# Performance work log

Hardware: AMD Instinct MI355X
Metric: run time of the kernel (lower is better)

The kernel has to match this reference:

```python
import math
import jax
import jax.numpy as jnp
from jax import lax

D_MODEL = 1024
BATCH = 16
SEQ = 2048
DEPTH = 4
DEC_BATCH = 2
DEC_SEQ = 8192

ATTN_HEADS = 8
ATTN_KV_HEADS = 2
HEAD_DIM = 64
ATTN_Q_WIDTH = ATTN_HEADS * HEAD_DIM
ATTN_KV_WIDTH = ATTN_KV_HEADS * HEAD_DIM
WINDOW = 128
ATTN_BLOCK = 128
NUM_BUCKETS = 32
MAX_DISTANCE = 128

GMLP_WIDTH = 512
GMLP_GROUPS = 4
GMLP_CHUNK = 128

SSD_INNER = 1024
SSD_HEAD_DIM = 64
SSD_HEADS = SSD_INNER // SSD_HEAD_DIM
SSD_GROUPS = 2
SSD_STATE = 128
SSD_CONV = 3
SSD_CHUNK = 128
SSD_XBC = SSD_INNER + 2 * SSD_GROUPS * SSD_STATE
N_DIR = 2

N_BRANCH = 3
FF_DIM = 4 * D_MODEL
EPS = 1e-6
NEG_INF = -1e30

IN_WIDTHS = (ATTN_Q_WIDTH, ATTN_KV_WIDTH, ATTN_KV_WIDTH, GMLP_WIDTH, GMLP_WIDTH,
             SSD_INNER, SSD_XBC, N_DIR * SSD_HEADS, N_BRANCH * D_MODEL)
IN_PROJ = sum(IN_WIDTHS)


def _split_points(widths):
    pts, acc = [], 0
    for w in widths[:-1]:
        acc += w
        pts.append(acc)
    return pts


def rms_f32(x, g):
    xf = x.astype(jnp.float32)
    return xf * lax.rsqrt(jnp.mean(xf * xf, axis=-1, keepdims=True) + EPS) * g.astype(jnp.float32)


def rms_norm(x, g):
    return rms_f32(x, g).astype(x.dtype)


def t5_bucket(rel):
    nb = NUM_BUCKETS // 2
    max_exact = nb // 2
    ret = jnp.where(rel > 0, nb, 0)
    n = jnp.abs(rel)
    n_safe = jnp.maximum(n, 1).astype(jnp.float32)
    large = max_exact + (jnp.log(n_safe / max_exact) / math.log(MAX_DISTANCE / max_exact)
                         * (nb - max_exact)).astype(jnp.int32)
    large = jnp.minimum(large, nb - 1)
    return ret + jnp.where(n < max_exact, n, large)


def window_attention(q, k, v, q_g, k_g, sink, rel_bias):
    b, s, _ = q.shape
    nb = s // ATTN_BLOCK
    grp = ATTN_HEADS // ATTN_KV_HEADS
    blk = ATTN_BLOCK
    qn = rms_f32(q.reshape(b, s, ATTN_HEADS, HEAD_DIM), q_g) * (HEAD_DIM ** -0.5)
    qn = qn.reshape(b, nb, blk, ATTN_KV_HEADS, grp, HEAD_DIM)
    kn = rms_f32(k.reshape(b, s, ATTN_KV_HEADS, HEAD_DIM), k_g)
    vv = v.reshape(b, s, ATTN_KV_HEADS, HEAD_DIM).astype(jnp.float32)

    def windows(t):
        tp = jnp.pad(t, ((0, 0), (blk, blk), (0, 0), (0, 0)))
        tb = tp.reshape(b, nb + 2, blk, ATTN_KV_HEADS, HEAD_DIM)
        return jnp.concatenate([tb[:, :-2], tb[:, 1:-1], tb[:, 2:]], axis=2)

    kw = windows(kn)
    vw = windows(vv)
    scores = jnp.einsum('bnqhgd,bnkhd->bnhgqk', qn, kw)
    qi = jnp.arange(blk)[:, None]
    ki = jnp.arange(3 * blk)[None, :]
    rel = ki - blk - qi
    bias = rel_bias[t5_bucket(rel)].astype(jnp.float32)
    bias = bias.transpose(2, 0, 1).reshape(ATTN_KV_HEADS, grp, blk, 3 * blk)
    key_pos = jnp.arange(nb)[:, None] * blk - blk + ki
    mask = (jnp.abs(rel) <= WINDOW)[None] & ((key_pos >= 0) & (key_pos < s))[:, None, :]
    scores = jnp.where(mask[None, :, None, None], scores + bias, NEG_INF)
    snk = sink.astype(jnp.float32).reshape(ATTN_KV_HEADS, grp)[None, None, :, :, None, None]
    m = jnp.maximum(jnp.max(scores, axis=-1, keepdims=True), snk)
    pr = jnp.exp(scores - m)
    denom = jnp.sum(pr, axis=-1, keepdims=True) + jnp.exp(snk - m)
    out = jnp.einsum('bnhgqk,bnkhd->bnqhgd', pr / denom, vw)
    return out.reshape(b, s, ATTN_Q_WIDTH)


def spatial_gating(u, v, ln_g, ln_b, w_s, b_s):
    b, s, _ = u.shape
    u = jax.nn.gelu(u)
    vf = jax.nn.gelu(v).astype(jnp.float32)
    mu = jnp.mean(vf, axis=-1, keepdims=True)
    var = jnp.mean(jnp.square(vf - mu), axis=-1, keepdims=True)
    vn = ((vf - mu) * lax.rsqrt(var + EPS) * ln_g.astype(jnp.float32) + ln_b.astype(jnp.float32)).astype(u.dtype)
    vn = vn.reshape(b, s // GMLP_CHUNK, GMLP_CHUNK, GMLP_GROUPS, GMLP_WIDTH // GMLP_GROUPS)
    sv = jnp.einsum('gts,bcsge->bctge', w_s, vn) + b_s.T[:, :, None]
    return u * sv.reshape(b, s, GMLP_WIDTH)


def ssd_chunked(x, dt, a, bm, cm):
    b, s, h, p = x.shape
    g = bm.shape[2]
    j = h // g
    nc = s // SSD_CHUNK
    L = SSD_CHUNK
    xdt = (x.astype(jnp.float32) * dt[..., None]).reshape(b, nc, L, g, j, p)
    acum = jnp.cumsum((dt * a).reshape(b, nc, L, g, j), axis=2)
    bc = bm.reshape(b, nc, L, g, SSD_STATE)
    cc = cm.reshape(b, nc, L, g, SSD_STATE)
    seg = acum[:, :, :, None] - acum[:, :, None, :]
    tri = jnp.tril(jnp.ones((L, L), dtype=bool))
    decay = jnp.exp(jnp.where(tri[:, :, None, None], seg, -jnp.inf))
    cb = jnp.einsum('bclgn,bcsgn->bclsg', cc, bc)
    y_diag = jnp.einsum('bclsg,bclsgj,bcsgjp->bclgjp', cb, decay, xdt)
    decay_to_end = jnp.exp(acum[:, :, -1:] - acum)
    states = jnp.einsum('bclgn,bclgj,bclgjp->bcgjpn', bc, decay_to_end, xdt)
    chunk_decay = jnp.exp(acum[:, :, -1])

    def step(carry, inp):
        st, dec = inp
        return carry * dec[..., None, None] + st, carry

    init = jnp.zeros((b, g, j, p, SSD_STATE), dtype=states.dtype)
    _, prev = lax.scan(step, init, (jnp.swapaxes(states, 0, 1), jnp.swapaxes(chunk_decay, 0, 1)))
    prev = jnp.swapaxes(prev, 0, 1)
    y_off = jnp.einsum('bclgn,bcgjpn,bclgj->bclgjp', cc, prev, jnp.exp(acum))
    return (y_diag + y_off).reshape(b, s, h, p)


def ssd_branch(z, xbc, dt_raw, conv_w, conv_b, dt_bias, a_log, d_skip, norm_g):
    b, s, _ = xbc.shape
    pad = SSD_CONV // 2
    xp = jnp.pad(xbc, ((0, 0), (pad, pad), (0, 0)))
    conv = conv_b + xp[:, 0:s] * conv_w[0]
    for i in range(1, SSD_CONV):
        conv = conv + xp[:, i:i + s] * conv_w[i]
    xbc = jax.nn.silu(conv)
    xs, bm, cm = jnp.split(xbc, [SSD_INNER, SSD_INNER + SSD_GROUPS * SSD_STATE], axis=-1)
    xs = xs.reshape(b, s, SSD_HEADS, SSD_HEAD_DIM)
    bm = bm.reshape(b, s, SSD_GROUPS, SSD_STATE)
    cm = cm.reshape(b, s, SSD_GROUPS, SSD_STATE)
    dt = jax.nn.softplus(dt_raw.astype(jnp.float32).reshape(b, s, N_DIR, SSD_HEADS) + dt_bias.astype(jnp.float32))
    a = -jnp.exp(a_log.astype(jnp.float32))
    y_fwd = ssd_chunked(xs, dt[:, :, 0], a[0], bm, cm)
    flip = lambda t: jnp.flip(t, axis=1)
    y_bwd = flip(ssd_chunked(flip(xs), flip(dt[:, :, 1]), a[1], flip(bm), flip(cm)))
    y = y_fwd + y_bwd + d_skip.astype(jnp.float32)[:, None] * xs.astype(jnp.float32)
    y = y.reshape(b, s, SSD_INNER) * jax.nn.silu(z.astype(jnp.float32))
    yn = rms_f32(y.reshape(b, s, SSD_GROUPS, SSD_INNER // SSD_GROUPS), norm_g.reshape(SSD_GROUPS, -1))
    return yn.reshape(b, s, SSD_INNER).astype(z.dtype)


def encoder_layer(x, rel_bias, p):
    b, s, _ = x.shape
    xn = rms_norm(x, p['norm_mix_g'])
    proj = xn @ p['w_in']
    q, k, v, gu, gv, z, xbc, dt_raw, gates = jnp.split(proj, _split_points(IN_WIDTHS), axis=-1)
    y_a = window_attention(q, k, v, p['q_norm_g'], p['k_norm_g'], p['attn_sink'], rel_bias).astype(x.dtype)
    y_b = spatial_gating(gu, gv, p['gmlp_ln_g'], p['gmlp_ln_b'], p['w_spatial'], p['b_spatial'])
    y_c = ssd_branch(z, xbc, dt_raw, p['conv_w'], p['conv_b'], p['dt_bias'], p['a_log'], p['d_skip'], p['ssd_norm_g'])
    gt = jax.nn.sigmoid(gates.astype(jnp.float32)).astype(x.dtype).reshape(b, s, N_BRANCH, D_MODEL)
    merged = (gt[:, :, 0] * (y_a @ p['w_up_attn'])
              + gt[:, :, 1] * (y_b @ p['w_up_gmlp'])
              + gt[:, :, 2] * (y_c @ p['w_up_ssd']))
    h = x + merged @ p['w_out']
    hn = rms_norm(h, p['norm_ff_g'])
    ff = jnp.square(jax.nn.relu(hn @ p['w_ff1'])) @ p['w_ff2']
    return h + ff


def setup_inputs(seed: int = 0) -> dict:
    key = jax.random.key(seed)
    ks = jax.random.split(key, 32)
    f32 = jnp.float32

    def nrm(k, shape, scale):
        return jax.random.normal(k, shape, f32) * scale

    def gain(k, shape):
        return 1.0 + 0.05 * jax.random.normal(k, shape, f32)

    dt0 = jnp.exp(jax.random.uniform(ks[15], (DEPTH, N_DIR, SSD_HEADS), f32, math.log(1e-3), math.log(1e-1)))
    return {
        'x_prompt': nrm(ks[0], (BATCH, SEQ, D_MODEL), 1.0),
        'x_sample': nrm(ks[1], (DEC_BATCH, DEC_SEQ, D_MODEL), 1.0),
        'rel_bias': nrm(ks[2], (NUM_BUCKETS, ATTN_HEADS), 0.5),
        'norm_mix_g': gain(ks[3], (DEPTH, D_MODEL)),
        'w_in': nrm(ks[4], (DEPTH, D_MODEL, IN_PROJ), D_MODEL ** -0.5),
        'q_norm_g': gain(ks[5], (DEPTH, HEAD_DIM)),
        'k_norm_g': gain(ks[6], (DEPTH, HEAD_DIM)),
        'attn_sink': nrm(ks[7], (DEPTH, ATTN_HEADS), 1.0),
        'gmlp_ln_g': gain(ks[8], (DEPTH, GMLP_WIDTH)),
        'gmlp_ln_b': nrm(ks[9], (DEPTH, GMLP_WIDTH), 0.02),
        'w_spatial': nrm(ks[10], (DEPTH, GMLP_GROUPS, GMLP_CHUNK, GMLP_CHUNK), GMLP_CHUNK ** -0.5),
        'b_spatial': gain(ks[11], (DEPTH, GMLP_GROUPS, GMLP_CHUNK)),
        'conv_w': nrm(ks[12], (DEPTH, SSD_CONV, SSD_XBC), SSD_CONV ** -0.5),
        'conv_b': nrm(ks[13], (DEPTH, SSD_XBC), 0.02),
        'dt_bias': dt0 + jnp.log(-jnp.expm1(-dt0)),
        'a_log': jnp.log(jax.random.uniform(ks[14], (DEPTH, N_DIR, SSD_HEADS), f32, 1.0, 16.0)),
        'd_skip': gain(ks[16], (DEPTH, SSD_HEADS)),
        'ssd_norm_g': gain(ks[17], (DEPTH, SSD_INNER)),
        'w_up_attn': nrm(ks[18], (DEPTH, ATTN_Q_WIDTH, D_MODEL), ATTN_Q_WIDTH ** -0.5),
        'w_up_gmlp': nrm(ks[19], (DEPTH, GMLP_WIDTH, D_MODEL), GMLP_WIDTH ** -0.5),
        'w_up_ssd': nrm(ks[20], (DEPTH, SSD_INNER, D_MODEL), SSD_INNER ** -0.5),
        'w_out': nrm(ks[21], (DEPTH, D_MODEL, D_MODEL), D_MODEL ** -0.5),
        'norm_ff_g': gain(ks[22], (DEPTH, D_MODEL)),
        'w_ff1': nrm(ks[23], (DEPTH, D_MODEL, FF_DIM), D_MODEL ** -0.5),
        'w_ff2': nrm(ks[24], (DEPTH, FF_DIM, D_MODEL), FF_DIM ** -0.5),
    }


def reference(x_prompt, x_sample, rel_bias, norm_mix_g, w_in, q_norm_g, k_norm_g, attn_sink,
              gmlp_ln_g, gmlp_ln_b, w_spatial, b_spatial, conv_w, conv_b, dt_bias, a_log, d_skip,
              ssd_norm_g, w_up_attn, w_up_gmlp, w_up_ssd, w_out, norm_ff_g, w_ff1, w_ff2):
    y_prompt = x_prompt
    y_sample = x_sample
    for l in range(DEPTH):
        p = {
            'norm_mix_g': norm_mix_g[l], 'w_in': w_in[l],
            'q_norm_g': q_norm_g[l], 'k_norm_g': k_norm_g[l], 'attn_sink': attn_sink[l],
            'gmlp_ln_g': gmlp_ln_g[l], 'gmlp_ln_b': gmlp_ln_b[l],
            'w_spatial': w_spatial[l], 'b_spatial': b_spatial[l],
            'conv_w': conv_w[l], 'conv_b': conv_b[l], 'dt_bias': dt_bias[l], 'a_log': a_log[l],
            'd_skip': d_skip[l], 'ssd_norm_g': ssd_norm_g[l],
# ... rest of the reference not shown
```

## Files before the change

### kernel.hip

```cpp
#include <hip/hip_runtime.h>
#include <hip/hip_fp16.h>
#include <hip/hip_cooperative_groups.h>
#include <type_traits>
namespace cg = cooperative_groups;

#ifndef MULTI_LAUNCH
#define MULTI_LAUNCH 0
#endif

typedef _Float16 h16;
using h16x8 = __attribute__((ext_vector_type(8))) _Float16;
using h16x4 = __attribute__((ext_vector_type(4))) _Float16;
using h16x2 = __attribute__((ext_vector_type(2))) _Float16;
using f32x4 = __attribute__((ext_vector_type(4))) float;

constexpr int LDP = 7456, TG = 16384, NLAYER = 4, LDH = 4160;
constexpr int CQ = 0, CK = 512, CV = 640, CGU = 768, CGV = 1280, CZ = 1792, CX = 2816, CDT = 4352, CG = 4384;
constexpr float EPS = 1e-6f;
constexpr long O_WIN = 0, O_UPA = 7456L * 1024, O_UPB = O_UPA + 524288, O_UPC = O_UPB + 524288, O_WOUT = O_UPC + 1048576,
               O_FF1 = O_WOUT + 1048576, O_FF2 = O_FF1 + 4194304, O_WSP = O_FF2 + 1024L * LDH, WL = O_WSP + 65536;
constexpr int SHM_GEMM = 131072, SHM_TOTAL = 163840, SHM_TAB = 162816;
constexpr int NSTEPS = 1 + 3 * 32;

#define PFIELDS(X)                                                                                                         \
  X(0, const float*, x_prompt) X(1, const float*, x_sample) X(2, const float*, rel_bias) X(3, const float*, norm_mix_g)    \
  X(4, const float*, w_in) X(5, const float*, q_norm_g) X(6, const float*, k_norm_g) X(7, const float*, attn_sink)         \
  X(8, const float*, gmlp_ln_g) X(9, const float*, gmlp_ln_b) X(10, const float*, w_spatial) X(11, const float*, b_spatial) \
  X(12, const float*, conv_w) X(13, const float*, conv_b) X(14, const float*, dt_bias) X(15, const float*, a_log)          \
  X(16, const float*, d_skip) X(17, const float*, ssd_norm_g) X(18, const float*, w_up_attn) X(19, const float*, w_up_gmlp) \
  X(20, const float*, w_up_ssd) X(21, const float*, w_out) X(22, const float*, norm_ff_g) X(23, const float*, w_ff1)       \
  X(24, const float*, w_ff2) X(25, float*, out) X(26, h16*, wt) X(27, h16*, proj) X(28, h16*, bufA) X(29, h16*, bufB)      \
  X(30, h16*, st) X(31, float*, rssX) X(32, float*, rssH) X(33, float*, dtbuf) X(34, float*, dec) X(35, float*, ssq) X(36, unsigned*, bar)
struct Params {
#define X(i, T, n) T n;
  PFIELDS(X)
#undef X
  int step_lo, step_hi;
};

__device__ __forceinline__ float wave_sum(float v) {
#pragma unroll
  for (int o = 32; o > 0; o >>= 1) v += __shfl_xor(v, o, 64);
  return v;
}
__device__ __forceinline__ float gelu_t(float x) {
  float u2 = 1.5957691216057308f * (x + 0.044715f * x * x * x);
  return x * __builtin_amdgcn_rcpf(1.f + __expf(-u2));
}
__device__ __forceinline__ float silu_f(float x) { return x * __builtin_amdgcn_rcpf(1.f + __expf(-x)); }
__device__ __forceinline__ float clampf(float x, float lo, float hi) { return fminf(fmaxf(x, lo), hi); }

__device__ __forceinline__ int opaque_tid() { int t = threadIdx.x; asm volatile("" : "+v"(t)); return t; }
__device__ __forceinline__ int opaque_bid() { int b = blockIdx.x; asm volatile("" : "+s"(b)); return b; }
#define CTX const int TIDX = opaque_tid(); const int BIDX = opaque_bid(); (void)TIDX; (void)BIDX

__device__ void prep_tile(const float* __restrict__ src, int K, int N, h16* __restrict__ dst, const float* __restrict__ scale,
                          int nt, int kt, char* shm, int ldd = 0) {
  CTX;
  float(*tile)[65] = (float(*)[65])shm;
  const int tid = TIDX;
  const int n0 = nt * 64, k0 = kt * 64;
  {
    int nn = tid & 63, kk0 = tid >> 6;
#pragma unroll
    for (int i = 0; i < 8; ++i) {
      int kk = kk0 + 8 * i;
      float v = 0.f;
      if (n0 + nn < N) {
        v = src[(size_t)(k0 + kk) * N + n0 + nn];
        if (scale) v *= scale[k0 + kk];
      }
      tile[kk][nn] = v;
    }
  }
  __syncthreads();
  {
    int kk = tid & 63, nn0 = tid >> 6;
#pragma unroll
    for (int i = 0; i < 8; ++i) {
      int nn = nn0 + 8 * i;
      if (n0 + nn < N) dst[(size_t)(n0 + nn) * (ldd ? ldd : K) + k0 + kk] = (h16)tile[kk][nn];
    }
  }
  __syncthreads();
}

__device__ void phase_prep(const Params& p, char* shm, int l_lo, int l_hi) {
  CTX;
  constexpr int T_IN = 117 * 16, T_UA = 16 * 8, T_UC = 16 * 16, T_F = 64 * 16, T_SP = 16;
  constexpr int PER = T_IN + 2 * T_UA + 2 * T_UC + 2 * T_F + T_SP;
  for (int item = BIDX; item < PER * (l_hi - l_lo); item += gridDim.x) {
    int l = l_lo + item / PER, r = item % PER;
    h16* wl = p.wt + (size_t)l * WL;
    if (r < T_IN) { prep_tile(p.w_in + (size_t)l * 1024 * LDP, 1024, LDP, wl + O_WIN, p.norm_mix_g + l * 1024, r / 16, r % 16, shm); continue; }
    r -= T_IN;
    if (r < T_UA) { prep_tile(p.w_up_attn + (size_t)l * 512 * 1024, 512, 1024, wl + O_UPA, nullptr, r / 8, r % 8, shm); continue; }
    r -= T_UA;
    if (r < T_UA) { prep_tile(p.w_up_gmlp + (size_t)l * 512 * 1024, 512, 1024, wl + O_UPB, nullptr, r / 8, r % 8, shm); continue; }
    r -= T_UA;
    if (r < T_UC) { int hf = r >> 7, rr = r & 127; prep_tile(p.w_up_ssd + (size_t)l * 1024 * 1024 + (size_t)hf * 512 * 1024, 512, 1024, wl + O_UPC + hf * 524288, p.ssd_norm_g + l * 1024 + hf * 512, rr / 8, rr % 8, shm); continue; }
    r -= T_UC;
    if (r < T_UC) { prep_tile(p.w_out + (size_t)l * 1024 * 1024, 1024, 1024, wl + O_WOUT, nullptr, r / 16, r % 16, shm); continue; }
    r -= T_UC;
    if (r < T_F) { prep_tile(p.w_ff1 + (size_t)l * 1024 * 4096, 1024, 4096, wl + O_FF1, p.norm_ff_g + l * 1024, r / 16, r % 16, shm); continue; }
    r -= T_F;
    if (r < T_F) { prep_tile(p.w_ff2 + (size_t)l * 4096 * 1024, 4096, 1024, wl + O_FF2, nullptr, r / 64, r % 64, shm, LDH); continue; }
    r -= T_F;
    {
      const float* s = p.w_spatial + (size_t)l * 65536 + r * 4096;
      h16* d = wl + O_WSP + r * 4096;
      for (int i = TIDX; i < 4096; i += 512) d[i] = (h16)s[i];
    }
  }
}

__device__ void phase_pre(const Params& p, int g) {
  CTX;
  const float* xin = (g < 2) ? p.x_prompt + (size_t)g * TG * 1024 : p.x_sample;
  float* xo = p.out + (size_t)g * TG * 1024;
  const int wid = TIDX >> 6, lane = TIDX & 63;
  for (int row = BIDX * 8 + wid; row < TG; row += gridDim.x * 8) {
    const float4* s4 = (const float4*)(xin + (size_t)row * 1024);
    float4* d4 = (float4*)(xo + (size_t)row * 1024);
    float ss = 0.f;
#pragma unroll
    for (int i = 0; i < 4; ++i) {
      int idx = i * 64 + lane;
      float4 v = s4[idx];
      d4[idx] = v;
      ss += v.x * v.x + v.y * v.y + v.z * v.z + v.w * v.w;
      h16x4 hv = {(h16)v.x, (h16)v.y, (h16)v.z, (h16)v.w};
      *(h16x4*)(p.bufA + (size_t)row * 1024 + idx * 4) = hv;
    }
    ss = wave_sum(ss);
    if (lane == 0) p.rssX[row] = ss;
  }
}

#define LAS __attribute__((address_space(3)))
constexpr int BK = 64, HALF = 128, HTB = HALF * BK * 2;
__device__ __forceinline__ int lds_byte(int r, int c) {
  const int st = (r >> 4) * 2 + (c >> 5), rr = r & 15, cc = c & 31, ob = rr * 64 + cc * 2;
  return st * 1024 + (ob ^ (((ob >> 9) & 1) << 5));
}
__device__ __forceinline__ void stage_rc(int b, int& R, int& C) {
  const int st = b / 1024, sb = b % 1024, swz = sb ^ (((sb >> 9) & 1) << 5);
  R = (st >> 1) * 16 + swz / 64;
  C = (st & 1) * 32 + (swz % 64) / 2;
}
__device__ __forceinline__ int perm32(int rho) { const int n = rho >> 4, i = rho & 15; return 8 * (i >> 2) + 4 * n + (i & 3); }

struct Unit { const char* A; const char* B; int pm, pn, seg; };

__device__ __forceinline__ void tile_map(int t, int total, int nN, int& pm, int& pn) {
  int base = t & ~255, i = t & 255;
  int R = min(256, total - base);
  int id = (R & 7) ? t : base + (i & 7) * (R >> 3) + (i >> 3);
  int band = id / (8 * nN), w = id % (8 * nN);
  pm = band * 8 + (w & 7);
  pn = w >> 3;
}

template <class Sched, class Epi>
__device__ __forceinline__ void gemm_phase(LAS unsigned char* lds, const int lda, const int ldb, const int nt, const Sched& S, const Epi& E) {
  CTX;
  const int tid = TIDX, wid = __builtin_amdgcn_readfirstlane(tid >> 6), lane = tid & 63, wr = wid >> 2, wc = wid & 3, fr = lane & 15, fq = lane >> 4;
  unsigned voffA[2], voffB[2];
#pragma unroll
  for (int i = 0; i < 2; ++i) {
    int R, C;
    stage_rc(tid * 16 + i * 8192, R, C);
    const int Rb = (R & ~31) + perm32(R & 31);
    voffA[i] = (unsigned)(R * lda + C) * 2u;
    voffB[i] = (unsigned)(Rb * ldb + C) * 2u;
  }
  const size_t kstep = (size_t)(BK * 2);
  const size_t hstepA = (size_t)HALF * lda * 2, hstepB = (size_t)HALF * ldb * 2;
  const unsigned ldsw = (unsigned)wid * 1024u;
  const int aoff = lds_byte(wr * 64 + fr, fq * 8), boff = lds_byte(wc * 32 + fr, fq * 8);
#define G_SA(b, h) (((b)*2 + (h)) * HTB)
#define G_SB(b, h) ((4 + (b)*2 + (h)) * HTB)
#define G_STAGE(bufoff, gbase, voff)                                                                                        \
  do {                                                                                                                      \
    _Pragma("unroll") for (int _i = 0; _i < 2; ++_i) __builtin_amdgcn_global_load_lds(                                      \
        (const unsigned*)((const char*)(gbase) + (voff)[_i]), (LAS unsigned*)(lds + (bufoff) + ldsw + _i * 8192), 16, 0, 0); \
  } while (0)
#define G_LDA(dst, b, h)                                                                                                    \
  do {                                                                                                                      \
    _Pragma("unroll") for (int m = 0; m < 4; ++m) _Pragma("unroll") for (int k = 0; k < 2; ++k) dst[m][k] =                 \
        *(const LAS h16x8*)(lds + G_SA(b, h) + aoff + m * 2048 + k * 1024);                                                 \
  } while (0)
#define G_LDB(dst, b, h)                                                                                                    \
  do {                                                                                                                      \
    _Pragma("unroll") for (int n = 0; n < 2; ++n) _Pragma("unroll") for (int k = 0; k < 2; ++k) dst[n][k] =                 \
        *(const LAS h16x8*)(lds + G_SB(b, h) + boff + n * 2048 + k * 1024);                                                 \
  } while (0)
#define G_MMA(ai, bj, At_, Bt_)                                                                                             \
  do {                                                                                                                      \
    __builtin_amdgcn_s_setprio(1);                                                                                          \
    _Pragma("unroll") for (int m = 0; m < 4; ++m) _Pragma("unroll") for (int n = 0; n < 2; ++n)                             \
    _Pragma("unroll") for (int k = 0; k < 2; ++k) acc[ai][bj][m][n] =                                                       \
        __builtin_amdgcn_mfma_f32_16x16x32_f16(Bt_[n][k], At_[m][k], acc[ai][bj][m][n], 0, 0, 0);                           \
    __builtin_amdgcn_s_setprio(0);                                                                                          \
  } while (0)
#define G_WAIT_V(n) asm volatile("s_waitcnt vmcnt(" #n ")" ::: "memory")
#define G_WAIT_L(n) asm volatile("s_waitcnt lgkmcnt(" #n ")" ::: "memory")
#define G_BAR __builtin_amdgcn_s_barrier()
#define G_SCHED __builtin_amdgcn_sched_barrier(0)
#define G_ZERO                                                                                       \
  _Pragma("unroll") for (int a = 0; a < 2; ++a) _Pragma("unroll") for (int b = 0; b < 2; ++b)        \
  _Pragma("unroll") for (int m = 0; m < 4; ++m) _Pragma("unroll") for (int n = 0; n < 2; ++n) acc[a][b][m][n] = f32x4{0.f, 0.f, 0.f, 0.f}
  Unit cur, nxt;
  int ui = 0;
  if (!S.next(0, cur)) return;
  f32x4 acc[2][2][4][2];
  G_ZERO;
  h16x8 At[4][2], B0[2][2], B1[2][2];
  const char* cA = cur.A;
  const char* cB = cur.B;
  G_STAGE(G_SB(0, 0), cB, voffB); G_STAGE(G_SA(0, 0), cA, voffA); G_STAGE(G_SB(0, 1), cB + hstepB, voffB); G_STAGE(G_SA(0, 1), cA + hstepA, voffA);
  if (wr == 1) G_BAR;
  G_WAIT_V(4); G_BAR;
  G_STAGE(G_SB(1, 0), cB + kstep, voffB); G_STAGE(G_SA(1, 0), cA + kstep, voffA); G_STAGE(G_SB(1, 1), cB + hstepB + kstep, voffB);
  G_WAIT_V(6); G_BAR;
  for (;;) {
    const typename Epi::Pre pre = E.prefetch(cur, wr, fr);
    const bool has_next = S.next(ui + 1, nxt);
    const char* nA = has_next ? nxt.A : cA;
    const char* nB = has_next ? nxt.B : cB;
    for (int t = 0; t < nt; t += 2) {
      const bool last = (t == nt - 2);
      const char* a1 = cA + (size_t)(t + 1) * kstep;
      const char* a2 = last ? nA : cA + (size_t)(t + 2) * kstep;
      const char* b2 = last ? nB : cB + (size_t)(t + 2) * kstep;
      const char* a3 = a2 + kstep;
      const char* b3 = b2 + kstep;
      G_LDB(B0, 0, 0); G_SCHED; G_LDA(At, 0, 0); G_STAGE(G_SA(1, 1), a1 + hstepA, voffA);
      G_WAIT_L(8); G_BAR; G_WAIT_L(0); G_MMA(0, 0, At, B0); G_BAR; G_SCHED;
      G_LDB(B1, 0, 1); G_STAGE(G_SB(0, 0), b2, voffB);
      G_BAR; G_WAIT_L(0); G_MMA(0, 1, At, B1); G_BAR;
      G_LDA(At, 0, 1); G_STAGE(G_SA(0, 0), a2, voffA);
      G_BAR; G_WAIT_L(0); G_MMA(1, 0, At, B0); G_BAR; G_SCHED;
      G_STAGE(G_SB(0, 1), b2 + hstepB, voffB);
      G_WAIT_V(6); G_BAR; G_MMA(1, 1, At, B1); G_BAR;
      G_LDB(B0, 1, 0); G_SCHED; G_LDA(At, 1, 0); G_STAGE(G_SA(0, 1), a2 + hstepA, voffA);
// ... 286 lines not shown
#pragma unroll
    for (int j = 0; j < 8; ++j) { qgA[j] = qg[fq * 8 + j]; qgB[j] = qg[32 + fq * 8 + j]; }
    for (int i = TIDX; i < 64 * 24; i += 512) VT[(i / 24) * KP + 384 + (i % 24)] = (h16)0.f;
    {
      h16x8 kvr[6], vvr[6];
#pragma unroll
      for (int k = 0; k < 6; ++k) {
        int task = TIDX + k * 512, r = task >> 3, c = (task & 7) * 8;
        int kp = q0 - 128 + r;
        const h16x8 zero = {0, 0, 0, 0, 0, 0, 0, 0};
        const bool valid = (kp >= 0) && (kp < S);
        const h16* rp = p.proj + (size_t)(seq * S + min(max(kp, 0), S - 1)) * LDP;
        kvr[k] = *(const h16x8*)(rp + CK + hk * 64 + c);
        vvr[k] = *(const h16x8*)(rp + CV + hk * 64 + c);
        kvr[k] = valid ? kvr[k] : zero;
        vvr[k] = valid ? vvr[k] : zero;
      }
#pragma unroll
      for (int k = 0; k < 6; ++k) {
        int task = TIDX + k * 512, r = task >> 3, c = (task & 7) * 8;
        float kf[8], ss = 0.f;
#pragma unroll
        for (int j = 0; j < 8; ++j) { kf[j] = (float)kvr[k][j]; ss += kf[j] * kf[j]; }
        ss += __shfl_xor(ss, 1, 64);
        ss += __shfl_xor(ss, 2, 64);
        ss += __shfl_xor(ss, 4, 64);
        float rs = rsqrtf(ss * (1.f / 64.f) + EPS);
        h16x8 kn;
#pragma unroll
        for (int j = 0; j < 8; ++j) { kn[j] = (h16)(kf[j] * rs * kg[c + j]); VT[(c + j) * KP + r] = vvr[k][j]; }
        *(h16x8*)(Ks + r * KS + c) = kn;
      }
    }
    __syncthreads();
    const bool edge = (q0 == 0) || (q0 == S - 128);
    const float sinkv = p.attn_sink[l * 8 + hq];
#pragma unroll 1
    for (int qi = 0; qi < 4; ++qi) {
      const int qt = (wid & 1) * 4 + qi, i = qt * 16 + fr;
      h16* qrow = p.proj + (size_t)(seq * S + q0 + i) * LDP + CQ + hq * 64;
      h16x8 qa = qa_n, qb = qb_n;
      if (qi < 3) {
        const h16* qrn = qrow + (size_t)16 * LDP;
        qa_n = *(const h16x8*)(qrn + fq * 8); qb_n = *(const h16x8*)(qrn + 32 + fq * 8);
      }
      {
        float ss = 0.f;
#pragma unroll
        for (int j = 0; j < 8; ++j) ss += (float)qa[j] * (float)qa[j] + (float)qb[j] * (float)qb[j];
        ss += __shfl_xor(ss, 16, 64);
        ss += __shfl_xor(ss, 32, 64);
        const float rs = rsqrtf(ss * (1.f / 64.f) + EPS) * 0.125f;
#pragma unroll
        for (int j = 0; j < 8; ++j) {
          qa[j] = (h16)((float)qa[j] * rs * qgA[j]);
          qb[j] = (h16)((float)qb[j] * rs * qgB[j]);
        }
      }
      f32x4 sc[18];
#pragma unroll
      for (int kt = 0; kt < 17; ++kt) {
        const h16* kr = Ks + ((qt + kt) * 16 + fr) * KS + fq * 8;
        f32x4 acc = {0.f, 0.f, 0.f, 0.f};
        acc = __builtin_amdgcn_mfma_f32_16x16x32_f16(*(const h16x8*)kr, qa, acc, 0, 0, 0);
        acc = __builtin_amdgcn_mfma_f32_16x16x32_f16(*(const h16x8*)(kr + 32), qb, acc, 0, 0, 0);
        sc[kt] = acc;
      }
      sc[17] = f32x4{0.f, 0.f, 0.f, 0.f};
      float mx = sinkv;
      const int d0 = 4 * fq - fr;
      const float* bl = bias_s + gq * 257 + d0;
      if (!edge) {
#pragma unroll
        for (int kt = 0; kt < 17; ++kt) {
#pragma unroll
          for (int j = 0; j < 4; ++j) {
            const int rel = kt * 16 + d0 + j;
            float s;
            if (kt == 0) s = (rel >= 0) ? sc[kt][j] + bl[max(j, -d0)] : -1e30f;
            else if (kt == 16) s = (rel <= 256) ? sc[kt][j] + bl[min(256 + j, 256 - d0)] : -1e30f;
            else s = sc[kt][j] + bl[kt * 16 + j];
            sc[kt][j] = s;
            mx = fmaxf(mx, s);
          }
        }
      } else {
#pragma unroll
        for (int kt = 0; kt < 17; ++kt) {
#pragma unroll
          for (int j = 0; j < 4; ++j) {
            const int r = (qt + kt) * 16 + 4 * fq + j, rel = r - i, kp = q0 - 128 + r;
            const bool valid = (rel >= 0) && (rel <= 256) && (kp >= 0) && (kp < S);
            const float s = valid ? sc[kt][j] + bias_s[gq * 257 + min(max(rel, 0), 256)] : -1e30f;
            sc[kt][j] = s;
            mx = fmaxf(mx, s);
          }
        }
      }
      mx = fmaxf(mx, __shfl_xor(mx, 16, 64));
      mx = fmaxf(mx, __shfl_xor(mx, 32, 64));
      float sum = 0.f;
#pragma unroll
      for (int kt = 0; kt < 17; ++kt) {
#pragma unroll
        for (int j = 0; j < 4; ++j) { float pe = __expf(sc[kt][j] - mx); sc[kt][j] = pe; sum += pe; }
      }
      sum += __shfl_xor(sum, 16, 64);
      sum += __shfl_xor(sum, 32, 64);
      sum += __expf(sinkv - mx);
      const float inv = 1.f / sum;
      h16x8 pb[9];
#pragma unroll
      for (int u = 0; u < 9; ++u) {
#pragma unroll
        for (int j = 0; j < 4; ++j) { pb[u][j] = (h16)sc[2 * u][j]; pb[u][4 + j] = (h16)sc[2 * u + 1][j]; }
      }
#pragma unroll
      for (int dt = 0; dt < 4; ++dt) {
        f32x4 acc = {0.f, 0.f, 0.f, 0.f};
        const h16* vr = VT + (dt * 16 + fr) * KP + qt * 16 + 4 * fq;
#pragma unroll
        for (int u = 0; u < 9; ++u) {
          h16x4 va = *(const h16x4*)(vr + u * 32), vb = *(const h16x4*)(vr + u * 32 + 16);
          h16x8 a = {va[0], va[1], va[2], va[3], vb[0], vb[1], vb[2], vb[3]};
          acc = __builtin_amdgcn_mfma_f32_16x16x32_f16(a, pb[u], acc, 0, 0, 0);
        }
        h16x4 ov = {(h16)(acc[0] * inv), (h16)(acc[1] * inv), (h16)(acc[2] * inv), (h16)(acc[3] * inv)};
        if (!dry) *(h16x4*)(qrow + dt * 16 + 4 * fq) = ov;
      }
    }
    __syncthreads();
  }
}

__device__ void phase_gmlp(const Params& p, int l, char* shm, int dry) {
  CTX;
  constexpr int GP = 136;
  h16* vnT = (h16*)shm;
  h16* Ws = vnT + 128 * GP;
  float* mean_s = (float*)(Ws + 128 * GP);
  float* rstd_s = mean_s + 128;
  const int wid = TIDX >> 6, lane = TIDX & 63, fr = lane & 15, fq = lane >> 4;
  const float* lng = p.gmlp_ln_g + l * 512;
  const float* lnb = p.gmlp_ln_b + l * 512;
  const int nitems = (TG / 128) * 2;
  for (int item = BIDX; item < nitems; item += gridDim.x) {
    const int half = item & 1, t0 = (item >> 1) * 128;
    const int row = TIDX >> 2, part = TIDX & 3;
    const h16* rp = p.proj + (size_t)(t0 + row) * LDP + CGV;
    {
      float sum = 0.f, sq = 0.f;
#pragma unroll
      for (int c = 0; c < 128; c += 8) {
        h16x8 v = *(const h16x8*)(rp + part * 128 + c);
#pragma unroll
        for (int j = 0; j < 8; ++j) { float ge = gelu_t((float)v[j]); sum += ge; sq += ge * ge; }
      }
      sum += __shfl_xor(sum, 1, 64); sum += __shfl_xor(sum, 2, 64);
      sq += __shfl_xor(sq, 1, 64); sq += __shfl_xor(sq, 2, 64);
      float mean = sum * (1.f / 512.f);
      float var = fmaxf(sq * (1.f / 512.f) - mean * mean, 0.f);
      if (part == 0) { mean_s[row] = mean; rstd_s[row] = rsqrtf(var + EPS); }
    }
#pragma unroll 1
    for (int gi = 0; gi < 2; ++gi) {
      const int grp = half * 2 + gi;
      __syncthreads();
      {
        const float mean = mean_s[row], rstd = rstd_s[row];
#pragma unroll
        for (int c = 0; c < 32; c += 8) {
          int cl = part * 32 + c;
          h16x8 v = *(const h16x8*)(rp + grp * 128 + cl);
#pragma unroll
          for (int j = 0; j < 8; ++j) {
            float ge = gelu_t((float)v[j]);
            vnT[(cl + j) * GP + row] = (h16)((ge - mean) * rstd * lng[grp * 128 + cl + j] + lnb[grp * 128 + cl + j]);
          }
        }
        const h16* w = p.wt + (size_t)l * WL + O_WSP + grp * 16384;
#pragma unroll
        for (int k = 0; k < 4; ++k) {
          int e = (TIDX + k * 512) * 8, tt = e >> 7, s0 = e & 127;
          *(h16x8*)(Ws + tt * GP + s0) = *(const h16x8*)(w + e);
        }
      }
      __syncthreads();
      const int t = wid * 16 + fr;
      h16x8 bfrag[4];
#pragma unroll
      for (int ks = 0; ks < 4; ++ks) bfrag[ks] = *(const h16x8*)(Ws + t * GP + ks * 32 + fq * 8);
      const float bsv = p.b_spatial[(size_t)l * 512 + grp * 128 + t];
      h16* ubase = p.proj + (size_t)(t0 + t) * LDP + CGU + grp * 128 + 4 * fq;
      h16x4 uvs[8];
#pragma unroll
      for (int et = 0; et < 8; ++et) uvs[et] = *(const h16x4*)(ubase + et * 16);
#pragma unroll
      for (int et = 0; et < 8; ++et) {
        f32x4 acc = {0.f, 0.f, 0.f, 0.f};
#pragma unroll
        for (int ks = 0; ks < 4; ++ks)
          acc = __builtin_amdgcn_mfma_f32_16x16x32_f16(*(const h16x8*)(vnT + (et * 16 + fr) * GP + ks * 32 + fq * 8), bfrag[ks], acc, 0, 0, 0);
        h16* up = ubase + et * 16;
        h16x4 uv = uvs[et], ov;
#pragma unroll
        for (int j = 0; j < 4; ++j) ov[j] = (h16)(gelu_t((float)uv[j]) * (acc[j] + bsv));
        if (!dry) *(h16x4*)up = ov;
      }
    }
    __syncthreads();
  }
}

constexpr int SP = 136;
struct Raw3 { h16x8 p, c, n; };
__device__ __forceinline__ Raw3 conv_load(const h16* rp, bool hp, bool hn) {
  const h16x8 zero = {0, 0, 0, 0, 0, 0, 0, 0};
  Raw3 r;
  r.c = *(const h16x8*)rp;
  r.p = *(const h16x8*)(hp ? rp - LDP : rp);
  r.n = *(const h16x8*)(hn ? rp + LDP : rp);
  r.p = hp ? r.p : zero;
  r.n = hn ? r.n : zero;
  return r;
}
__device__ __forceinline__ void conv_apply(const Raw3& r, const float4* __restrict__ cwS, float (&o)[8]) {
#pragma unroll
  for (int j = 0; j < 8; ++j) {
    const float4 w = cwS[j];
    float v = w.w + (float)r.p[j] * w.x + (float)r.c[j] * w.y + (float)r.n[j] * w.z;
    o[j] = silu_f(v);
  }
}
__device__ __forceinline__ void ssd_dt_cum(const Params& p, int l, int t0, int grp, float* dts, float* cums, int TIDX) {
#pragma unroll
  for (int i = TIDX; i < 2048; i += 512) {
    int tok = i >> 4, j = i & 15, col = (j >> 3) * 16 + grp * 8 + (j & 7);
    float v = p.dtbuf[(size_t)(t0 + tok) * 32 + col] + p.dt_bias[l * 32 + col];
    dts[j * 128 + tok] = (v > 20.f) ? v : log1pf(expf(v));
  }
  __syncthreads();
  const int wid = TIDX >> 6, lane = TIDX & 63;
#pragma unroll
  for (int k = 0; k < 2; ++k) {
    const int combo = wid * 2 + k, dir = combo >> 3;
    const float a = -expf(p.a_log[l * 32 + dir * 16 + grp * 8 + (combo & 7)]);
    const int e0 = lane * 2;
    const int ta = dir ? 127 - e0 : e0, tb = dir ? 126 - e0 : e0 + 1;
    float v0 = dts[combo * 128 + ta] * a, v1 = dts[combo * 128 + tb] * a;
    float s = v0 + v1;
#pragma unroll
    for (int o = 1; o < 64; o <<= 1) {
      float n = __shfl_up(s, o, 64);
      if (lane >= o) s += n;
    }
    cums[combo * 128 + tb] = s;
    cums[combo * 128 + ta] = s - v1;
  }
  __syncthreads();
}

__device__ void phase_ssd_state(const Params& p, int g, int l, char* shm) {
  CTX;
  const int S = (g < 2) ? 2048 : 8192;
  h16* BT = (h16*)shm;
  h16* XT = BT + 128 * SP;
  float* dts = (float*)(XT + 64 * SP);
  float* cums = dts + 2048;
  h16* wv = (h16*)(cums + 2048);
  float4* cwS = (float4*)(wv + 2048);
  const int wid = TIDX >> 6, lane = TIDX & 63, fr = lane & 15, fq = lane >> 4;
  const float* cw = p.conv_w + (size_t)l * 4608;
  const float* cb = p.conv_b + (size_t)l * 1536;
  for (int item = BIDX; item < 256; item += gridDim.x) {
    const int grp = item & 1, ch = item >> 1, t0 = ch * 128, tl0 = t0 & (S - 1);
#pragma unroll
    for (int i = TIDX; i < 640; i += 512) {
      int c = (i < 128) ? 1024 + grp * 128 + i : grp * 512 + (i - 128);
      cwS[i] = float4{cw[c], cw[1536 + c], cw[3072 + c], cb[c]};
    }
    const int cs = TIDX & 127, cc8 = (TIDX >> 7) * 8;
    const bool hp = tl0 + cs > 0, hn = tl0 + cs < S - 1;
    const h16* xrow = p.proj + (size_t)(t0 + cs) * LDP + CX;
    Raw3 br[4];
#pragma unroll
    for (int k = 0; k < 4; ++k) br[k] = conv_load(xrow + 1024 + grp * 128 + cc8 + k * 32, hp, hn);
    Raw3 xr[2];
#pragma unroll
    for (int k = 0; k < 2; ++k) xr[k] = conv_load(xrow + grp * 512 + cc8 + k * 32, hp, hn);
    ssd_dt_cum(p, l, t0, grp, dts, cums, TIDX);
#pragma unroll
    for (int i = TIDX; i < 2048; i += 512) {
      int combo = i >> 7;
      float cend = cums[combo * 128 + ((combo >> 3) ? 0 : 127)];
      wv[i] = (h16)(__expf(cend - cums[i]) * dts[i]);
    }
    if (TIDX < 16) p.dec[(ch * 2 + grp) * 16 + TIDX] = __expf(cums[TIDX * 128 + ((TIDX >> 3) ? 0 : 127)]);
#pragma unroll
    for (int k = 0; k < 4; ++k) {
      float o[8];
      conv_apply(br[k], cwS + cc8 + k * 32, o);
#pragma unroll
      for (int j = 0; j < 8; ++j) BT[(cc8 + k * 32 + j) * SP + cs] = (h16)o[j];
    }
    __syncthreads();
    h16x8 af[4];
#pragma unroll
    for (int ks = 0; ks < 4; ++ks) af[ks] = *(const h16x8*)(BT + (wid * 16 + fr) * SP + ks * 32 + fq * 8);
#pragma unroll 1
    for (int hh = 0; hh < 8; ++hh) {
      __syncthreads();
#pragma unroll
      for (int k = 0; k < 2; ++k) {
        float o[8];
        conv_apply(xr[k], cwS + 128 + hh * 64 + cc8 + k * 32, o);
#pragma unroll
        for (int j = 0; j < 8; ++j) XT[(cc8 + k * 32 + j) * SP + cs] = (h16)o[j];
      }
      if (hh < 7) {
#pragma unroll
        for (int k = 0; k < 2; ++k) xr[k] = conv_load(xrow + grp * 512 + (hh + 1) * 64 + cc8 + k * 32, hp, hn);
      }
      __syncthreads();
#pragma unroll
      for (int dir = 0; dir < 2; ++dir) {
// ... 133 lines not shown
      }
#pragma unroll
      for (int k = 0; k < 2; ++k) {
        float o[8];
        conv_apply(xr[k], cwS + 256 + hh * 64 + cc8 + k * 32, o);
#pragma unroll
        for (int j = 0; j < 8; ++j) XT[(cc8 + k * 32 + j) * SP + cs] = (h16)o[j];
      }
      if (hh < 7) {
#pragma unroll
        for (int k = 0; k < 2; ++k) xr[k] = conv_load(xrow + grp * 512 + (hh + 1) * 64 + cc8 + k * 32, hp, hn);
      }
      h16x4 zv[4];
#pragma unroll
      for (int pt = 0; pt < 4; ++pt) zv[pt] = *(const h16x4*)(zrow + hh * 64 + pt * 16);
      const float cfl = cums[hh * 128 + lcol], cbl = cums[(8 + hh) * 128 + lcol];
#pragma unroll
      for (int st = 0; st < 8; ++st) {
        const int s0 = st * 16 + 4 * fq;
        f32x4 cfs = *(const f32x4*)(cums + hh * 128 + s0), cbs = *(const f32x4*)(cums + (8 + hh) * 128 + s0);
        f32x4 dfs = *(const f32x4*)(dts + hh * 128 + s0), dbs = *(const f32x4*)(dts + (8 + hh) * 128 + s0);
        h16x4 mv;
#pragma unroll
        for (int j = 0; j < 4; ++j) {
          const int s = s0 + j;
          float e = (s <= lcol) ? cfl - cfs[j] : cbl - cbs[j];
          float d = (s <= lcol) ? dfs[j] : dbs[j];
          float v = __expf(e) * d;
          if (s == lcol) v = dfs[j] + dbs[j];
          mv[j] = (h16)(cbT[st][j] * v);
        }
        *(h16x4*)(Ms + lcol * SP + s0) = mv;
      }
#pragma unroll
      for (int k = 0; k < 4; ++k) {
        int task = TIDX + k * 512, which = task >> 10, r = (task >> 4) & 63;
        *(h16x8*)((which ? Sb : Sf) + r * SP + sc8) = sfr[k];
      }
      __syncthreads();
      h16x8 mfrag[4];
#pragma unroll
      for (int ks = 0; ks < 4; ++ks) mfrag[ks] = *(const h16x8*)(Ms + lcol * SP + ks * 32 + fq * 8);
      const float ecf = __expf(cfl), ecb = __expf(cbl), Dk = p.d_skip[l * 16 + grp * 8 + hh];
#pragma unroll
      for (int pt = 0; pt < 4; ++pt) {
        f32x4 aY = {0.f, 0.f, 0.f, 0.f}, aF = aY, aB = aY;
#pragma unroll
        for (int ks = 0; ks < 4; ++ks) {
          const int o = (pt * 16 + fr) * SP + ks * 32 + fq * 8;
          aY = __builtin_amdgcn_mfma_f32_16x16x32_f16(*(const h16x8*)(XT + o), mfrag[ks], aY, 0, 0, 0);
          const h16x8 cf = *(const h16x8*)(Cs + lcol * SP + ks * 32 + fq * 8);
          aF = __builtin_amdgcn_mfma_f32_16x16x32_f16(*(const h16x8*)(Sf + o), cf, aF, 0, 0, 0);
          aB = __builtin_amdgcn_mfma_f32_16x16x32_f16(*(const h16x8*)(Sb + o), cf, aB, 0, 0, 0);
        }
        const int p0 = pt * 16 + 4 * fq;
        h16x4 ov;
#pragma unroll
        for (int j = 0; j < 4; ++j) {
          float x = (float)XT[(p0 + j) * SP + lcol];
          float y = aY[j] + ecf * aF[j] + ecb * aB[j] + Dk * x;
          float gt = y * silu_f((float)zv[pt][j]);
          ssq_acc += gt * gt;
          ov[j] = (h16)gt;
        }
        if (!dry) *(h16x4*)(zrow + hh * 64 + pt * 16) = ov;
      }
    }
    ssq_acc += __shfl_xor(ssq_acc, 16, 64);
    ssq_acc += __shfl_xor(ssq_acc, 32, 64);
    if (fq == 0 && !dry) p.ssq[(size_t)(t0 + lcol) * 2 + grp] = ssq_acc;
    __syncthreads();
  }
}

#define XB_TMO 128
#define XB_XCNT(j) (256 + 64 * (j))
#define XB_XSUB(j) (1280 + 64 * (j))
#define XB_XGEN(j) (2304 + 64 * (j))
#define XB_TOP 3328
#define XB_TOPGEN 3392
#define XCD_BAR_WORDS 3456
#define XB_SPIN_CAP (1u << 20)
__device__ __forceinline__ unsigned xb_ld(unsigned* p) { return __hip_atomic_load(p, __ATOMIC_RELAXED, __HIP_MEMORY_SCOPE_AGENT); }
__device__ __forceinline__ unsigned xb_add(unsigned* p, unsigned v) { return __hip_atomic_fetch_add(p, v, __ATOMIC_RELAXED, __HIP_MEMORY_SCOPE_AGENT); }
__device__ __forceinline__ unsigned xb_xcc_id() { return (unsigned)__builtin_amdgcn_s_getreg((3 << 11) | 20) & 0xFu; }
#define XB_SPIN(cond, bar)                                                                        \
  do {                                                                                            \
    unsigned _sp = 0;                                                                             \
    while (cond) {                                                                                \
      __builtin_amdgcn_s_sleep(1);                                                                \
      if ((++_sp & 255u) == 0u) {                                                                 \
        if (xb_ld(&(bar)[XB_TMO])) break;                                                         \
        if (_sp > XB_SPIN_CAP) { atomicAdd(&(bar)[XB_TMO], 1u); break; }                          \
      }                                                                                           \
    }                                                                                             \
  } while (0)
__device__ __forceinline__ void xcd_barrier_complete(unsigned* bar, unsigned x, unsigned& nloc, unsigned& nx) {
  const unsigned G = gridDim.x;
  unsigned sum, cnt, mine, sp = 0u;
  for (;;) {
    sum = 0u; cnt = 0u; mine = 0u;
#pragma unroll
    for (unsigned j = 0; j < 16; ++j) { const unsigned c = xb_ld(&bar[XB_XCNT(j)]); sum += c; cnt += (c > 0u) ? 1u : 0u; mine = (j == x) ? c : mine; }
    if (sum == G) break;
    __builtin_amdgcn_s_sleep(1);
    if ((++sp & 255u) == 0u) { if (xb_ld(&bar[XB_TMO])) break; if (sp > XB_SPIN_CAP) { atomicAdd(&bar[XB_TMO], 1u); break; } }
  }
  nloc = mine > 0u ? mine : 1u; nx = cnt > 0u ? cnt : 1u;
}
__device__ __forceinline__ void xcd_barrier(unsigned* bar, unsigned x, volatile LAS unsigned* st) {
  asm volatile("s_waitcnt vmcnt(0)" ::: "memory");
  __syncthreads();
  if (threadIdx.x == 0) {
    __builtin_amdgcn_s_waitcnt(0);
    unsigned nloc = st[0], nx = st[1];
    if (nloc == 0u) { xcd_barrier_complete(bar, x, nloc, nx); st[0] = nloc; st[1] = nx; }
    const unsigned old = xb_add(&bar[XB_XSUB(x)], 1u);
    const unsigned gen = old / nloc;
    if (old + 1u == (gen + 1u) * nloc) {
      __builtin_amdgcn_fence(__ATOMIC_RELEASE, "agent");
      asm volatile("s_waitcnt vmcnt(0)" ::: "memory");
      const unsigned og = xb_add(&bar[XB_TOP], 1u);
      const unsigned tg = og / nx;
      if (og + 1u == (tg + 1u) * nx) xb_add(&bar[XB_TOPGEN], 1u);
      else XB_SPIN(xb_ld(&bar[XB_TOPGEN]) == tg, bar);
      __builtin_amdgcn_fence(__ATOMIC_ACQUIRE, "agent");
      xb_add(&bar[XB_XGEN(x)], 1u);
      asm volatile("s_waitcnt vmcnt(0)" ::: "memory");
    } else {
      XB_SPIN(xb_ld(&bar[XB_XGEN(x)]) == gen, bar);
      __builtin_amdgcn_fence(__ATOMIC_ACQUIRE, "agent");
      asm volatile("s_waitcnt vmcnt(0)" ::: "memory");
    }
  }
  __syncthreads();
}

__device__ __forceinline__ unsigned long long rd_tab(const unsigned* tab, int i) {
  unsigned lo = __builtin_amdgcn_readfirstlane(tab[2 * i]), hi = __builtin_amdgcn_readfirstlane(tab[2 * i + 1]);
  return ((unsigned long long)hi << 32) | lo;
}
template <class T> __device__ __forceinline__ T* as_global(unsigned long long v) {
  return (T*)(__attribute__((address_space(1))) T*)v;
}
__device__ __forceinline__ Params load_params(const unsigned* tab) {
  Params q;
#define X(i, T, n) q.n = as_global<std::remove_pointer_t<T>>(rd_tab(tab, i));
  PFIELDS(X)
#undef X
  q.step_lo = 0; q.step_hi = 0;
  return q;
}
#define LP const Params p = load_params(tab)
__device__ void run_step(const unsigned* tab, const int s, char* shm) {
#pragma unroll 1
  for (int k = 0; k < 2; ++k) {
    int g = 0, l = 0, ph = 9, pl = -1;
    if (s == 0) pl = 0;
    else {
      const int t = s - 1, r = t & 31;
      g = t >> 5; l = r >> 3; ph = r & 7;
      if (g == 0 && l == 0 && ph >= 1 && ph <= 3) pl = ph;
    }
    const bool prep_first = (s == 0) || (blockIdx.x & 1);
    const int code = (k == 0) ? ((pl >= 0 && prep_first) ? 8 : ph) : ((s == 0) ? 10 : (pl < 0 ? 9 : (prep_first ? ph : 8)));
    switch (code) {
      case 0: { LP; phase_inproj(p, l, shm); } break;
      case 1:
        if (blockIdx.x & 1) { { LP; phase_gmlp(p, l, shm, 0); } { LP; phase_ssd_state(p, g, l, shm); } }
        else { { LP; phase_ssd_state(p, g, l, shm); } { LP; phase_gmlp(p, l, shm, 0); } }
        break;
      case 2:
        if (blockIdx.x & 1) { { LP; phase_attn(p, g, l, shm, 0); } { LP; phase_ssd_scan(p, g, 0); } }
        else { { LP; phase_ssd_scan(p, g, 0); } { LP; phase_attn(p, g, l, shm, 0); } }
        break;
      case 3: { LP; phase_ssd_out(p, g, l, shm, 0); } break;
      case 4: { LP; phase_merge(p, l, shm); } break;
      case 5: { LP; phase_wout(p, g, l, shm); } break;
      case 6: { LP; phase_ff1(p, l, shm); } break;
      case 7: { { LP; phase_ff2(p, g, l, shm); } if (l == NLAYER - 1 && g < 2) { LP; phase_pre(p, g + 1); } } break;
      case 8: { LP; phase_prep(p, shm, pl, pl + 1); } break;
      case 10: { LP; phase_pre(p, 0); } break;
      default: break;
    }
  }
}

__global__ void __launch_bounds__(512, 2) mega(Params p) {
  extern __shared__ __attribute__((aligned(16))) char shm[];
  unsigned long long* tab = (unsigned long long*)(shm + SHM_TAB);
  volatile LAS unsigned* bst = (volatile LAS unsigned*)(LAS unsigned*)(shm + SHM_TAB - 16);
  if (threadIdx.x == 0) {
#define X(i, T, n) tab[i] = (unsigned long long)p.n;
    PFIELDS(X)
#undef X
    bst[0] = 0u; bst[1] = 0u;
  }
  const int lo = p.step_lo, hi = p.step_hi;
  unsigned* bar = p.bar;
  const unsigned xcc = xb_xcc_id();
  __syncthreads();
  if (threadIdx.x == 0) (void)xb_add(&bar[XB_XCNT(xcc)], 1u);
  for (int s = lo; s < hi; ++s) {
    if (s > lo) {
      if (s == lo + 1) cg::this_grid().sync();
      else xcd_barrier(as_global<unsigned>(rd_tab((const unsigned*)tab, 36)), xcc, bst);
    }
    run_step((const unsigned*)tab, s, shm);
  }
}

extern "C" void kernel_launch(void* const* d_in, const int* in_sizes, int n_in, void* d_out, int out_size, void* d_ws,
                              size_t ws_size, hipStream_t stream) {
  Params p{};
  {
    const float** fp = (const float**)&p;
    for (int i = 0; i < 25; ++i) fp[i] = (const float*)d_in[i];
  }
  p.out = (float*)d_out;
  char* ws = (char*)d_ws;
  size_t off = 0;
  p.wt = (h16*)(ws + off); off += (size_t)NLAYER * WL * 2;
  p.proj = (h16*)(ws + off); off += (size_t)TG * LDP * 2;
  p.bufA = (h16*)(ws + off); off += (size_t)TG * 1024 * 2;
  p.bufB = (h16*)(ws + off); off += (size_t)TG * 1024 * 2;
  p.st = (h16*)(ws + off); off += (size_t)64 << 20;
  p.rssX = (float*)(ws + off); off += (size_t)TG * 4;
  p.rssH = (float*)(ws + off); off += (size_t)TG * 4;
  p.dtbuf = (float*)(ws + off); off += (size_t)TG * 32 * 4;
  p.dec = (float*)(ws + off); off += (size_t)128 * 32 * 4;
  p.ssq = (float*)(ws + off); off += (size_t)TG * 2 * 4;
  p.bar = (unsigned*)(ws + off); off += (size_t)XCD_BAR_WORDS * 4;
  static int grid_blocks = 0;
  if (!grid_blocks) {
    (void)hipFuncSetAttribute((const void*)mega, hipFuncAttributeMaxDynamicSharedMemorySize, SHM_TOTAL);
    int dev = 0, cus = 0, per_cu = 0;
    (void)hipGetDevice(&dev);
    (void)hipDeviceGetAttribute(&cus, hipDeviceAttributeMultiprocessorCount, dev);
    (void)hipOccupancyMaxActiveBlocksPerMultiprocessor(&per_cu, mega, 512, SHM_TOTAL);
    grid_blocks = cus * per_cu;
    if (grid_blocks > 256 || grid_blocks <= 0) grid_blocks = 256;
  }
  (void)hipMemsetAsync(p.bar, 0, (size_t)XCD_BAR_WORDS * 4, stream);
#if MULTI_LAUNCH
  for (int s = 0; s < NSTEPS; ++s) {
    p.step_lo = s;
    p.step_hi = s + 1;
    hipLaunchKernelGGL(mega, dim3(grid_blocks), dim3(512), SHM_TOTAL, stream, p);
  }
#else
  p.step_lo = 0;
  p.step_hi = NSTEPS;
  void* args[] = {&p};
  (void)hipLaunchCooperativeKernel((void*)mega, dim3(grid_blocks), dim3(512), args, SHM_TOTAL, stream);
#endif
}
```

Before: 11.75 ms.

## Prep all layer weights in step zero and interleave gMLP row-stat loads

Weight conversion and transposition for all four layers now runs up front in step zero, together with the first pre-normalisation. This removes the earlier scheme that staggered per-layer prep across the first few layer-0 phases, interleaved with compute on alternating blocks. Separately, the gMLP LayerNorm loads switch from contiguous per-thread column ranges to an interleaved pattern, so the four threads of a row touch adjacent 16-byte segments. The trade-off is a larger serial prep step before any compute starts, in exchange for a simpler step dispatch.

```diff
diff --git a/kernel.hip b/kernel.hip
--- a/kernel.hip
+++ b/kernel.hip
@@ -85,12 +85,12 @@
   __syncthreads();
 }
 
-__device__ void phase_prep(const Params& p, char* shm, int l_lo, int l_hi) {
+__device__ void phase_prep(const Params& p, char* shm) {
   CTX;
   constexpr int T_IN = 117 * 16, T_UA = 16 * 8, T_UC = 16 * 16, T_F = 64 * 16, T_SP = 16;
   constexpr int PER = T_IN + 2 * T_UA + 2 * T_UC + 2 * T_F + T_SP;
-  for (int item = BIDX; item < PER * (l_hi - l_lo); item += gridDim.x) {
-    int l = l_lo + item / PER, r = item % PER;
+  for (int item = BIDX; item < PER * NLAYER; item += gridDim.x) {
+    int l = item / PER, r = item % PER;
     h16* wl = p.wt + (size_t)l * WL;
     if (r < T_IN) { prep_tile(p.w_in + (size_t)l * 1024 * LDP, 1024, LDP, wl + O_WIN, p.norm_mix_g + l * 1024, r / 16, r % 16, shm); continue; }
     r -= T_IN;
@@ -683,7 +683,7 @@
       float sum = 0.f, sq = 0.f;
 #pragma unroll
       for (int c = 0; c < 128; c += 8) {
-        h16x8 v = *(const h16x8*)(rp + part * 128 + c);
+        h16x8 v = *(const h16x8*)(rp + c * 4 + part * 8);
 #pragma unroll
         for (int j = 0; j < 8; ++j) { float ge = gelu_t((float)v[j]); sum += ge; sq += ge * ge; }
       }
@@ -701,7 +701,7 @@
         const float mean = mean_s[row], rstd = rstd_s[row];
 #pragma unroll
         for (int c = 0; c < 32; c += 8) {
-          int cl = part * 32 + c;
+          int cl = c * 4 + part * 8;
           h16x8 v = *(const h16x8*)(rp + grp * 128 + cl);
 #pragma unroll
           for (int j = 0; j < 8; ++j) {
@@ -1141,37 +1141,26 @@
   return q;
 }
 #define LP const Params p = load_params(tab)
-__device__ void run_step(const unsigned* tab, const int s, char* shm) {
-#pragma unroll 1
-  for (int k = 0; k < 2; ++k) {
-    int g = 0, l = 0, ph = 9, pl = -1;
-    if (s == 0) pl = 0;
-    else {
-      const int t = s - 1, r = t & 31;
-      g = t >> 5; l = r >> 3; ph = r & 7;
-      if (g == 0 && l == 0 && ph >= 1 && ph <= 3) pl = ph;
-    }
-    const bool prep_first = (s == 0) || (blockIdx.x & 1);
-    const int code = (k == 0) ? ((pl >= 0 && prep_first) ? 8 : ph) : ((s == 0) ? 10 : (pl < 0 ? 9 : (prep_first ? ph : 8)));
-    switch (code) {
-      case 0: { LP; phase_inproj(p, l, shm); } break;
-      case 1:
-        if (blockIdx.x & 1) { { LP; phase_gmlp(p, l, shm, 0); } { LP; phase_ssd_state(p, g, l, shm); } }
-        else { { LP; phase_ssd_state(p, g, l, shm); } { LP; phase_gmlp(p, l, shm, 0); } }
-        break;
-      case 2:
-        if (blockIdx.x & 1) { { LP; phase_attn(p, g, l, shm, 0); } { LP; phase_ssd_scan(p, g, 0); } }
-        else { { LP; phase_ssd_scan(p, g, 0); } { LP; phase_attn(p, g, l, shm, 0); } }
-        break;
-      case 3: { LP; phase_ssd_out(p, g, l, shm, 0); } break;
-      case 4: { LP; phase_merge(p, l, shm); } break;
-      case 5: { LP; phase_wout(p, g, l, shm); } break;
-      case 6: { LP; phase_ff1(p, l, shm); } break;
-      case 7: { { LP; phase_ff2(p, g, l, shm); } if (l == NLAYER - 1 && g < 2) { LP; phase_pre(p, g + 1); } } break;
-      case 8: { LP; phase_prep(p, shm, pl, pl + 1); } break;
-      case 10: { LP; phase_pre(p, 0); } break;
-      default: break;
-    }
+__device__ void run_step(const unsigned* tab, int s, char* shm) {
+  if (s == 0) { { LP; phase_prep(p, shm); } { LP; phase_pre(p, 0); } return; }
+  s -= 1;
+  const int g = s >> 5, r = s & 31;
+  const int l = r >> 3, ph = r & 7;
+  switch (ph) {
+    case 0: { LP; phase_inproj(p, l, shm); } break;
+    case 1:
+      if (blockIdx.x & 1) { { LP; phase_gmlp(p, l, shm, 0); } { LP; phase_ssd_state(p, g, l, shm); } }
+      else { { LP; phase_ssd_state(p, g, l, shm); } { LP; phase_gmlp(p, l, shm, 0); } }
+      break;
+    case 2:
+      if (blockIdx.x & 1) { { LP; phase_attn(p, g, l, shm, 0); } { LP; phase_ssd_scan(p, g, 0); } }
+      else { { LP; phase_ssd_scan(p, g, 0); } { LP; phase_attn(p, g, l, shm, 0); } }
+      break;
+    case 3: { LP; phase_ssd_out(p, g, l, shm, 0); } break;
+    case 4: { LP; phase_merge(p, l, shm); } break;
+    case 5: { LP; phase_wout(p, g, l, shm); } break;
+    case 6: { LP; phase_ff1(p, l, shm); } break;
+    default: { { LP; phase_ff2(p, g, l, shm); } if (l == NLAYER - 1 && g < 2) { LP; phase_pre(p, g + 1); } } break;
   }
 }
 
```

Result: no change. 11.64 ms (-0.9%).
